# Performance work log

Measured on AMD Instinct MI355X. Metric: run time of the kernel, lower is better.

Reference implementation:

```python
"""Hybrid decoder trunk: DEPTH layers, each a single pre-RMSNorm, adaLN-modulated mixer sub-layer.

Each layer runs two parallel token mixers on the same normalised, modulated input:
  A) multi-scale retention (RetNet) in chunkwise-recurrent form, with xPos-style rotation,
     per-head GroupNorm and a SiLU output gate;
  B) sliding-window (128) grouped-query softmax attention with learned per-head sinks
     (gpt-oss), NoPE, computed on banded 128-query blocks, with a SiLU output gate.
One combined input projection provides every branch's q/k/v/gate columns plus the two merge
gates. Each branch is projected to D_MODEL, merged by per-channel sigmoid gates, then sent
through one output projection and added to the residual scaled by the adaLN gate.

Inputs:  x (BATCH, SEQ, D_MODEL) float32, c (BATCH, D_MODEL) float32, per-layer weights
         stacked on a leading DEPTH axis.
Output:  (BATCH, SEQ, D_MODEL).
"""
import jax, jax.numpy as jnp
from jax import lax

D_MODEL = 2048
BATCH = 2
SEQ = 4096
DEPTH = 4

RET_HEADS = 8
RET_QK_DIM = D_MODEL // 16
RET_V_DIM = 2 * RET_QK_DIM
RET_QK_WIDTH = RET_HEADS * RET_QK_DIM
RET_V_WIDTH = RET_HEADS * RET_V_DIM
RET_CHUNK = 128
RET_ROT_BASE = 10000.0
SWA_HEAD_DIM = 64
SWA_Q_HEADS = D_MODEL // SWA_HEAD_DIM
SWA_KV_HEADS = 8
SWA_Q_WIDTH = SWA_Q_HEADS * SWA_HEAD_DIM
SWA_KV_WIDTH = SWA_KV_HEADS * SWA_HEAD_DIM
SWA_WINDOW = 128
SWA_BLOCK = 128
IN_SPLITS = (RET_QK_WIDTH, RET_QK_WIDTH, RET_V_WIDTH, RET_V_WIDTH,
             SWA_Q_WIDTH, SWA_KV_WIDTH, SWA_KV_WIDTH, SWA_Q_WIDTH,
             D_MODEL, D_MODEL)
IN_WIDTH = sum(IN_SPLITS)
EPS = 1e-6


def rms_norm(x, w):
    xf = x.astype(jnp.float32)
    y = xf * lax.rsqrt(jnp.mean(xf * xf, axis=-1, keepdims=True) + EPS)
    return (y * w.astype(jnp.float32)).astype(x.dtype)


def rotate(x, pos):
    """RetNet theta-rotation (rotate-half form). x (B,S,H,d) float32, pos (S,) float32."""
    half = x.shape[-1] // 2
    inv = 1.0 / (RET_ROT_BASE ** jnp.linspace(0.0, 1.0, half, dtype=jnp.float32))
    ang = pos[:, None] * inv[None, :]
    cos = jnp.cos(ang)[None, :, None, :]
    sin = jnp.sin(ang)[None, :, None, :]
    x1, x2 = x[..., :half], x[..., half:]
    return jnp.concatenate([x1 * cos - x2 * sin, x2 * cos + x1 * sin], axis=-1)


def retention(q, k, v):
    """Chunkwise-recurrent multi-scale retention. q,k (B,S,H,dk), v (B,S,H,dv), float32."""
    b, s, h, _ = q.shape
    nc = s // RET_CHUNK
    log_g = jnp.log1p(-jnp.exp2(-5.0 - jnp.arange(h, dtype=jnp.float32)))
    idx = jnp.arange(RET_CHUNK, dtype=jnp.float32)
    rel = idx[:, None] - idx[None, :]
    decay = jnp.where(rel >= 0, jnp.exp(log_g[:, None, None] * jnp.maximum(rel, 0.0)), 0.0)
    xi = jnp.exp(log_g[None, :] * (idx[:, None] + 1.0))[None, :, :, None]
    zeta = jnp.exp(log_g[None, :] * (RET_CHUNK - 1.0 - idx[:, None]))[None, :, :, None]
    g_chunk = jnp.exp(log_g * RET_CHUNK)[None, :, None, None]

    def to_chunks(t):
        return jnp.moveaxis(t.reshape(b, nc, RET_CHUNK, h, t.shape[-1]), 1, 0)

    def step(state, inp):
        qc, kc, vc = inp
        scores = jnp.einsum('bnhd,bmhd->bhnm', qc, kc) * decay
        inner = jnp.einsum('bhnm,bmhe->bnhe', scores, vc)
        cross = jnp.einsum('bnhd,bhde->bnhe', qc, state) * xi
        new_state = state * g_chunk + jnp.einsum('bmhd,bmhe->bhde', kc * zeta, vc)
        return new_state, inner + cross

    s0 = jnp.zeros((b, h, q.shape[-1], v.shape[-1]), jnp.float32)
    _, out = lax.scan(step, s0, (to_chunks(q), to_chunks(k), to_chunks(v)))
    return jnp.moveaxis(out, 0, 1).reshape(b, s, h, v.shape[-1])


def sliding_window_attention(q, k, v, sinks):
    """Banded causal GQA with per-head sinks. q (B,S,Hq,dh), k,v (B,S,Hkv,dh) -> (B,S,Hq*dh)."""
    b, s, hq, dh = q.shape
    hkv = k.shape[2]
    g = hq // hkv
    nb = s // SWA_BLOCK
    qb = q.reshape(b, nb, SWA_BLOCK, hkv, g, dh)

    def band(t):
        tb = t.reshape(b, nb, SWA_BLOCK, hkv, dh)
        prev = jnp.pad(tb, ((0, 0), (1, 0), (0, 0), (0, 0), (0, 0)))[:, :-1]
        return jnp.concatenate([prev, tb], axis=2)

    kb, vb = band(k), band(v)
    scores = jnp.einsum('bnqhgd,bnkhd->bnhgqk', qb, kb).astype(jnp.float32) * (dh ** -0.5)
    qi = jnp.arange(SWA_BLOCK)[:, None]
    ki = jnp.arange(2 * SWA_BLOCK)[None, :]
    dist = qi + SWA_BLOCK - ki
    in_window = (dist >= 0) & (dist < SWA_WINDOW)
    not_first = (jnp.arange(nb) > 0)[:, None, None]
    allowed = in_window[None] & (not_first | (ki >= SWA_BLOCK)[None])
    scores = jnp.where(allowed[None, :, None, None], scores, -jnp.inf)
    sink = sinks.astype(jnp.float32).reshape(hkv, g)[None, None, :, :, None, None]
    m = jnp.maximum(jnp.max(scores, axis=-1, keepdims=True), sink)
    p = jnp.exp(scores - m)
    probs = (p / (jnp.sum(p, axis=-1, keepdims=True) + jnp.exp(sink - m))).astype(v.dtype)
    out = jnp.einsum('bnhgqk,bnkhd->bnqhgd', probs, vb)
    return out.reshape(b, s, hq * dh)


def hybrid_layer(x, c_act, pos, norm_w, ada_w, ada_b, w_in, ret_gn_w, sinks, w_ret_o, w_swa_o, w_out):
    b, s, _ = x.shape
    shift, scale, gate = jnp.split(c_act @ ada_w + ada_b, 3, axis=-1)
    u = rms_norm(x, norm_w) * (1.0 + scale[:, None, :]) + shift[:, None, :]
    proj = u @ w_in
    offsets = []
    acc = 0
    for w in IN_SPLITS[:-1]:
        acc += w
        offsets.append(acc)
    rq, rk, rv, rg, sq, sk, sv, sg, mg_ret, mg_swa = jnp.split(proj, offsets, axis=-1)

    rq = rotate(rq.reshape(b, s, RET_HEADS, RET_QK_DIM).astype(jnp.float32), pos)
    rk = rotate(rk.reshape(b, s, RET_HEADS, RET_QK_DIM).astype(jnp.float32), pos) * (RET_QK_DIM ** -0.5)
    rv = rv.reshape(b, s, RET_HEADS, RET_V_DIM).astype(jnp.float32)
    r = retention(rq, rk, rv)
    mu = jnp.mean(r, axis=-1, keepdims=True)
    var = jnp.mean(jnp.square(r - mu), axis=-1, keepdims=True)
    r = ((r - mu) * lax.rsqrt(var + EPS)).reshape(b, s, RET_V_WIDTH)
    r = (r * ret_gn_w.astype(jnp.float32)).astype(x.dtype) * jax.nn.silu(rg)
    ret_y = r @ w_ret_o

    a = sliding_window_attention(sq.reshape(b, s, SWA_Q_HEADS, SWA_HEAD_DIM),
                                 sk.reshape(b, s, SWA_KV_HEADS, SWA_HEAD_DIM),
                                 sv.reshape(b, s, SWA_KV_HEADS, SWA_HEAD_DIM), sinks)
    swa_y = (a * jax.nn.silu(sg)) @ w_swa_o

    merged = jax.nn.sigmoid(mg_ret) * ret_y + jax.nn.sigmoid(mg_swa) * swa_y
    return x + gate[:, None, :] * (merged @ w_out)


def setup_inputs(seed: int = 0) -> dict:
    key = jax.random.key(seed)
    ks = jax.random.split(key, 14)
    d = D_MODEL
    f32 = jnp.float32
    nrm = lambda k, shape: jax.random.normal(k, shape, f32)
    return {
        "x": nrm(ks[0], (BATCH, SEQ, d)),
        "c": nrm(ks[1], (BATCH, d)),
        "norm_w": 1.0 + 0.02 * nrm(ks[2], (DEPTH, d)),
        "ada_w": nrm(ks[3], (DEPTH, d, 3 * d)) * (0.5 * d ** -0.5),
        "ada_b": 0.01 * nrm(ks[4], (DEPTH, 3 * d)),
        "w_in": nrm(ks[5], (DEPTH, d, IN_WIDTH)) * (d ** -0.5),
        "ret_gn_w": 1.0 + 0.02 * nrm(ks[6], (DEPTH, RET_V_WIDTH)),
        "attn_sinks": nrm(ks[7], (DEPTH, SWA_Q_HEADS)),
        "w_ret_o": nrm(ks[8], (DEPTH, RET_V_WIDTH, d)) * (RET_V_WIDTH ** -0.5),
        "w_swa_o": nrm(ks[9], (DEPTH, SWA_Q_WIDTH, d)) * (SWA_Q_WIDTH ** -0.5),
        "w_out": nrm(ks[10], (DEPTH, d, d)) * (d ** -0.5),
        "final_norm_w": 1.0 + 0.02 * nrm(ks[11], (d,)),
    }


def reference(x, c, norm_w, ada_w, ada_b, w_in, ret_gn_w, attn_sinks, w_ret_o, w_swa_o, w_out, final_norm_w):
    c_act = jax.nn.silu(c)
    pos = jnp.arange(x.shape[1], dtype=jnp.float32)
    h = x
    for l in range(DEPTH):
        h = hybrid_layer(h, c_act, pos, norm_w[l], ada_w[l], ada_b[l], w_in[l], ret_gn_w[l],
                         attn_sinks[l], w_ret_o[l], w_swa_o[l], w_out[l])
    return rms_norm(h, final_norm_w)
```

## Files before the change

kernel.hip:

```cpp
#include <hip/hip_runtime.h>
#include <hip/hip_cooperative_groups.h>
#include <cstdio>
#include <cstdint>
namespace cg = cooperative_groups;

#define LAS __attribute__((address_space(3)))
typedef _Float16 half_t;
typedef _Float16 h8 __attribute__((ext_vector_type(8)));
typedef _Float16 h4 __attribute__((ext_vector_type(4)));
typedef short s4v __attribute__((ext_vector_type(4)));
typedef float f32x4 __attribute__((ext_vector_type(4)));
typedef short s8v __attribute__((ext_vector_type(8)));
constexpr bool INPROJ_BF16 = true;
constexpr bool TAIL_BF16 = true;
__device__ __forceinline__ half_t op16(float f, bool bf) { return bf ? __builtin_bit_cast(half_t, (__bf16)f) : (half_t)f; }

constexpr int SEQ = 4096, NTOK = 8192, DM = 2048, NIN = 15360, DEPTH = 4;
constexpr int C_RQ = 0, C_RK = 1024, C_RV = 2048, C_RG = 4096, C_SQ = 6144, C_SK = 8192, C_SV = 8704, C_SG = 9216, C_MR = 11264, C_MS = 13312;
constexpr float EPS = 1e-6f;
constexpr size_t SZ_WIN = (size_t)NIN * DM * 2, SZ_WMRG = (size_t)DM * 4096 * 2, SZ_WOUT = (size_t)DM * DM * 2;
constexpr size_t WS_WIN = 0;
constexpr size_t WS_WMRG = WS_WIN + DEPTH * SZ_WIN;
constexpr size_t WS_WOUT = WS_WMRG + DEPTH * SZ_WMRG;
constexpr size_t WS_MOD = WS_WOUT + DEPTH * SZ_WOUT;
// ... 177 lines not shown
        const int row0 = u.pm * 256 + wr * 64 + fr, col0 = u.pn * 256 + wc * 32 + 8 * fq;
        unsigned base = (unsigned)(row0 * NIN + col0);
        asm volatile("" : "+v"(base));
        const half_t* bp0 = P + base;
#pragma unroll
        for (int ai = 0; ai < 2; ++ai)
#pragma unroll
            for (int m = 0; m < 4; ++m) { const half_t* rowp = bp0 + (size_t)(ai * 128 + m * 16) * NIN;
                __builtin_amdgcn_sched_barrier(0);
#pragma unroll
                for (int bj = 0; bj < 2; ++bj) { const h8 ga = *(const h8*)(rowp + C_MR + bj * 128), gb = *(const h8*)(rowp + C_MS + bj * 128);
#pragma unroll
                    for (int n = 0; n < 2; ++n)
#pragma unroll
                        for (int i = 0; i < 4; ++i) { const float a = (float)ga[4 * n + i], b = (float)gb[4 * n + i];
                            acc[ai][bj][m][n][i] *= (1.f + ex2(b * -1.44269504f)) * __builtin_amdgcn_rcpf(1.f + ex2(a * -1.44269504f)); } } }
    }
    __device__ __forceinline__ void operator()(const f32x4 (&acc)[2][2][4][2], const pg8::Unit& u, int wr, int wc, int fr, int fq) const {
        const int row0 = u.pm * 256 + wr * 64 + fr, col0 = u.pn * 256 + wc * 32 + 8 * fq;
#pragma unroll
        for (int ai = 0; ai < 2; ++ai)
#pragma unroll
            for (int m = 0; m < 4; ++m) { const size_t row = (size_t)(row0 + ai * 128 + m * 16);
#pragma unroll
                for (int bj = 0; bj < 2; ++bj) { const h8 gb = *(const h8*)(P + row * NIN + col0 + C_MS + bj * 128);
                    h8 o;
#pragma unroll
                    for (int n = 0; n < 2; ++n)
#pragma unroll
                        for (int i = 0; i < 4; ++i) o[4 * n + i] = op16(acc[ai][bj][m][n][i] * __builtin_amdgcn_rcpf(1.f + ex2((float)gb[4 * n + i] * -1.44269504f)), TAIL_BF16);
                    *(h8*)(O + row * DM + col0 + bj * 128) = o; } }
    }
};
template <bool XF32>
struct EpiOut {
    static constexpr bool PERM = true, HAS_MID = false, BJ_ADJ = false, BF16 = TAIL_BF16;
    const float* xin; const float* gate; half_t* H;
    __device__ __forceinline__ void mid(f32x4 (&)[2][2][4][2], const pg8::Unit&, int, int, int, int) const {}
    __device__ __forceinline__ void operator()(const f32x4 (&acc)[2][2][4][2], const pg8::Unit& u, int wr, int wc, int fr, int fq) const {
        const int row0 = u.pm * 256 + wr * 64 + fr, col0 = u.pn * 256 + wc * 32 + 8 * fq;
        const float* gp = gate + (size_t)((u.pm * 256) >> 12) * 6144 + col0;
        f32x4 gv[2][2];
#pragma unroll
        for (int bj = 0; bj < 2; ++bj)
#pragma unroll
            for (int n = 0; n < 2; ++n) gv[bj][n] = *(const f32x4*)(gp + bj * 128 + 4 * n);
#pragma unroll
        for (int ai = 0; ai < 2; ++ai)
#pragma unroll
            for (int m = 0; m < 4; ++m) { const size_t ro = (size_t)(row0 + ai * 128 + m * 16) * DM + col0;
#pragma unroll
                for (int bj = 0; bj < 2; ++bj) {
                    f32x4 x0, x1;
                    if (XF32) { x0 = *(const f32x4*)(xin + ro + bj * 128); x1 = *(const f32x4*)(xin + ro + bj * 128 + 4); }
                    else { const h8 xh = *(const h8*)(H + ro + bj * 128); x0 = (f32x4){(float)xh[0], (float)xh[1], (float)xh[2], (float)xh[3]}; x1 = (f32x4){(float)xh[4], (float)xh[5], (float)xh[6], (float)xh[7]}; }
                    const f32x4 y0 = x0 + gv[bj][0] * acc[ai][bj][m][0], y1 = x1 + gv[bj][1] * acc[ai][bj][m][1];
                    h8 o; o[0] = (half_t)y0[0]; o[1] = (half_t)y0[1]; o[2] = (half_t)y0[2]; o[3] = (half_t)y0[3]; o[4] = (half_t)y1[0]; o[5] = (half_t)y1[1]; o[6] = (half_t)y1[2]; o[7] = (half_t)y1[3];
                    *(h8*)(H + ro + bj * 128) = o; } }
    }
};

constexpr int I_IN = 64 * (NIN / 64), I_SQ = 64 * (DM / 64), I_SMALL = 3 * I_SQ;
struct TItem { const float* src; half_t* dst; int N, ldt; bool bf; };
__device__ __forceinline__ TItem titem(const Params& p, int l, int r, int lane) {
    const float* W; half_t* WT; int N, ldt, koff = 0;
    unsigned char* ws = p.ws;
    const bool bf = (r < I_IN) ? INPROJ_BF16 : TAIL_BF16;
    if (r < I_IN) { W = p.w_in + (size_t)l * DM * NIN; N = NIN; WT = (half_t*)(ws + WS_WIN + l * SZ_WIN); ldt = DM; }
    else { r -= I_IN; N = DM;
        if (r < I_SQ) { W = p.w_ret_o + (size_t)l * DM * DM; WT = (half_t*)(ws + WS_WMRG + l * SZ_WMRG); ldt = 4096; }
        else if (r < 2 * I_SQ) { r -= I_SQ; W = p.w_swa_o + (size_t)l * DM * DM; WT = (half_t*)(ws + WS_WMRG + l * SZ_WMRG); ldt = 4096; koff = 2048; }
        else { r -= 2 * I_SQ; W = p.w_out + (size_t)l * DM * DM; WT = (half_t*)(ws + WS_WOUT + l * SZ_WOUT); ldt = DM; } }
    const int nblk = N >> 6, kb = r / nblk, nb = r - kb * nblk, k0 = kb * 32, n0 = nb * 64;
    TItem t; t.N = N; t.ldt = ldt; t.bf = bf;
    t.src = W + (size_t)(k0 + (lane >> 4)) * N + n0 + (lane & 15) * 4;
    t.dst = WT + (size_t)(n0 + (lane >> 2)) * ldt + koff + k0 + 8 * (lane & 3);
    return t;
}
__device__ __forceinline__ void tload(const TItem& t, f32x4 (&v)[8]) {
#pragma unroll
    for (int i = 0; i < 8; ++i) v[i] = *(const f32x4*)(t.src + (size_t)(4 * i) * t.N);
}
__device__ __forceinline__ void tstore(const TItem& t, const f32x4 (&v)[8], LAS float* scr, int lane) {
    const int rr = lane >> 4, c4 = (lane & 15) * 4;
#pragma unroll
    for (int i = 0; i < 8; ++i) *(LAS f32x4*)(scr + (4 * i + rr) * 68 + c4) = v[i];
    asm volatile("s_waitcnt lgkmcnt(0)" ::: "memory");
    const int c = lane & 3;
#pragma unroll
    for (int j = 0; j < 4; ++j) { const int n = (lane >> 2) + 16 * j; const LAS float* s = scr + (8 * c) * 68 + n;
        h8 o;
#pragma unroll
        for (int e = 0; e < 8; ++e) o[e] = op16(s[e * 68], t.bf);
        *(h8*)(t.dst + (size_t)(16 * j) * t.ldt) = o; }
    asm volatile("s_waitcnt lgkmcnt(0)" ::: "memory");
}
__device__ __forceinline__ void convert_range(const Params& p, int l, int lo, int hi, LAS float* scr, int gw, int NGW, int lane) {
    int it = lo + gw;
    if (it >= hi) return;
    f32x4 cur[8], nxt[8];
    TItem tc = titem(p, l, it, lane);
    tload(tc, cur);
    for (;;) {
        const int itn = it + NGW; const bool more = itn < hi;
        TItem tn = tc;
        if (more) { tn = titem(p, l, itn, lane); tload(tn, nxt); }
        tstore(tc, cur, scr, lane);
        if (!more) break;
#pragma unroll
        for (int i = 0; i < 8; ++i) cur[i] = nxt[i];
        tc = tn; it = itn;
    }
}

__device__ __forceinline__ void phase_prep(const Params& p, LAS unsigned char* lds, int tid, int wave, int lane, int G) {
    unsigned char* ws = p.ws;
    float* mod = (float*)(ws + WS_MOD);
    for (int item = blockIdx.x; item < DEPTH * 24; item += G) {
        LAS float* cact = (LAS float*)lds; LAS float* red = (LAS float*)(lds + 16384);
        __syncthreads();
        for (int i = tid; i < 4096; i += 512) { const float cv = p.c[i]; cact[i] = cv / (1.f + expf(-cv)); }
        __syncthreads();
        const int l = item / 24, cgi = item - l * 24;
        const float* W = p.ada_w + (size_t)l * DM * 6144 + cgi * 256 + lane * 4;
        f32x4 a0 = {0.f, 0.f, 0.f, 0.f}, a1 = {0.f, 0.f, 0.f, 0.f};
        const int kb = wave * 256;
        for (int k = kb; k < kb + 256; k += 8) {
            f32x4 w[8];
#pragma unroll
            for (int i = 0; i < 8; ++i) w[i] = *(const f32x4*)(W + (size_t)(k + i) * 6144);
#pragma unroll
            for (int i = 0; i < 8; ++i) { a0 += w[i] * cact[k + i]; a1 += w[i] * cact[2048 + k + i]; }
        }
        *(LAS f32x4*)(red + (wave * 2 + 0) * 256 + lane * 4) = a0;
        *(LAS f32x4*)(red + (wave * 2 + 1) * 256 + lane * 4) = a1;
        __syncthreads();
        { const int b = tid >> 8, col = tid & 255; float s = p.ada_b[l * 6144 + cgi * 256 + col];
#pragma unroll
          for (int w = 0; w < 8; ++w) s += red[(w * 2 + b) * 256 + col];
          mod[(size_t)(l * 2 + b) * 6144 + cgi * 256 + col] = s; }
    }
    __syncthreads();
    { float* rot = (float*)(ws + WS_ROT);
      for (int idx = blockIdx.x * 512 + tid; idx < SEQ * 64; idx += G * 512) { const int pos = idx >> 6, j = idx & 63;
          const float inv = 1.0f / powf(10000.f, (float)j / 63.0f); const float ang = (float)pos * inv;
          rot[idx] = cosf(ang); rot[SEQ * 64 + idx] = sinf(ang); } }
    { LAS float* scr = (LAS float*)(lds + 32768 + wave * 8704);
      const int nb = (DEPTH * 24 < G) ? DEPTH * 24 : 0;
      if ((int)blockIdx.x >= nb) { const int gwa = ((int)blockIdx.x - nb) * 8 + wave, NGA = (G - nb) * 8;
          convert_range(p, 0, 0, I_IN + I_SMALL, scr, gwa, NGA, lane);
          convert_range(p, 1, I_IN, I_IN + I_SMALL, scr, gwa, NGA, lane); }
      const int gw = blockIdx.x * 8 + wave, NGW = G * 8;
      convert_range(p, 2, I_IN, I_IN + I_SMALL, scr, gw, NGW, lane);
      convert_range(p, 3, I_IN, I_IN + I_SMALL, scr, gw, NGW, lane);
      if (G != 256) for (int l = 1; l < DEPTH; ++l) convert_range(p, l, 0, I_IN, scr, gw, NGW, lane); }
}

__device__ __forceinline__ void phase_u(const Params& p, int l, const float* xin, int wave, int lane, int G) {
    half_t* U = (half_t*)(p.ws + WS_U); const float* mod = (const float*)(p.ws + WS_MOD);
    const int gw = blockIdx.x * 8 + wave, NGW = G * 8;
    for (int row = gw; row < NTOK; row += NGW) {
        const f32x4* xr = (const f32x4*)(xin + (size_t)row * DM) + lane;
        f32x4 v[8]; float ss = 0.f;
#pragma unroll
        for (int j = 0; j < 8; ++j) { v[j] = xr[64 * j]; ss += (v[j][0] * v[j][0] + v[j][1] * v[j][1]) + (v[j][2] * v[j][2] + v[j][3] * v[j][3]); }
        ss = wave_sum(ss, lane);
        const float rinv = 1.0f / sqrtf(ss * (1.f / DM) + EPS);
        const float* mb = mod + (size_t)(l * 2 + (row >> 12)) * 6144;
#pragma unroll
        for (int j = 0; j < 8; ++j) { const int col = 4 * lane + 256 * j;
            const f32x4 nw = *(const f32x4*)(p.norm_w + l * DM + col), sh = *(const f32x4*)(mb + col), sc = *(const f32x4*)(mb + 2048 + col);
            const f32x4 uu = (v[j] * rinv) * nw * (sc + 1.f) + sh;
            h4 o; o[0] = op16(uu[0], INPROJ_BF16); o[1] = op16(uu[1], INPROJ_BF16); o[2] = op16(uu[2], INPROJ_BF16); o[3] = op16(uu[3], INPROJ_BF16);
            *(h4*)(U + (size_t)row * DM + col) = o; }
    }
}
__device__ __forceinline__ float load_hrow(const half_t* hrow, int lane, f32x4 (&v)[8]) {
    float ss = 0.f;
#pragma unroll
    for (int j = 0; j < 4; ++j) { const h8 x = *(const h8*)(hrow + 8 * lane + 512 * j);
        v[2 * j] = (f32x4){(float)x[0], (float)x[1], (float)x[2], (float)x[3]}; v[2 * j + 1] = (f32x4){(float)x[4], (float)x[5], (float)x[6], (float)x[7]};
        ss += (v[2 * j][0] * v[2 * j][0] + v[2 * j][1] * v[2 * j][1]) + (v[2 * j][2] * v[2 * j][2] + v[2 * j][3] * v[2 * j][3]);
        ss += (v[2 * j + 1][0] * v[2 * j + 1][0] + v[2 * j + 1][1] * v[2 * j + 1][1]) + (v[2 * j + 1][2] * v[2 * j + 1][2] + v[2 * j + 1][3] * v[2 * j + 1][3]); }
    return ss;
}
__device__ __forceinline__ void phase_u_h(const Params& p, int l, int wave, int lane, int G) {
    half_t* U = (half_t*)(p.ws + WS_U); const float* mod = (const float*)(p.ws + WS_MOD); const half_t* Hh = (const half_t*)(p.ws + WS_H);
    const int gw = blockIdx.x * 8 + wave, NGW = G * 8;
    for (int row = gw; row < NTOK; row += NGW) {
        f32x4 v[8];
        const float ss = wave_sum(load_hrow(Hh + (size_t)row * DM, lane, v), lane);
        const float rinv = 1.0f / sqrtf(ss * (1.f / DM) + EPS);
        const float* mb = mod + (size_t)(l * 2 + (row >> 12)) * 6144;
#pragma unroll
        for (int j = 0; j < 4; ++j) { const int col = 8 * lane + 512 * j;
            h8 o;
#pragma unroll
            for (int hh = 0; hh < 2; ++hh) { const int c = col + 4 * hh;
                const f32x4 nw = *(const f32x4*)(p.norm_w + l * DM + c), sh = *(const f32x4*)(mb + c), sc = *(const f32x4*)(mb + 2048 + c);
                const f32x4 uu = (v[2 * j + hh] * rinv) * nw * (sc + 1.f) + sh;
                o[4 * hh] = op16(uu[0], INPROJ_BF16); o[4 * hh + 1] = op16(uu[1], INPROJ_BF16); o[4 * hh + 2] = op16(uu[2], INPROJ_BF16); o[4 * hh + 3] = op16(uu[3], INPROJ_BF16); }
            *(h8*)(U + (size_t)row * DM + col) = o; }
    }
}
__device__ __forceinline__ void phase_final(const Params& p, int wave, int lane, int G) {
    const half_t* Hh = (const half_t*)(p.ws + WS_H);
    const int gw = blockIdx.x * 8 + wave, NGW = G * 8;
    for (int row = gw; row < NTOK; row += NGW) {
        f32x4 v[8];
        const float ss = wave_sum(load_hrow(Hh + (size_t)row * DM, lane, v), lane);
        const float rinv = 1.0f / sqrtf(ss * (1.f / DM) + EPS);
#pragma unroll
        for (int j = 0; j < 4; ++j)
#pragma unroll
            for (int hh = 0; hh < 2; ++hh) { const int c = 8 * lane + 512 * j + 4 * hh;
                const f32x4 nw = *(const f32x4*)(p.fnorm_w + c);
                *(f32x4*)(p.out + (size_t)row * DM + c) = (v[2 * j + hh] * rinv) * nw; }
    }
}

constexpr int KSTR = 136, VSTR = 272;
constexpr int RV_OFF = 128 * KSTR * 2;
template <bool ZETA>
__device__ __forceinline__ void ret_stage(const Params& p, LAS unsigned char* lds, int tb, int h, int c, float logg, int tid) {
    const half_t* PR = (const half_t*)(p.ws + WS_PROJ); const float* rot = (const float*)(p.ws + WS_ROT);
    LAS half_t* Ks = (LAS half_t*)lds; LAS half_t* Vs = (LAS half_t*)(lds + RV_OFF);
#pragma unroll
    for (int i = 0; i < 2; ++i) { const int id = tid + 512 * i, pos = id >> 3, ch = id & 7;
        const half_t* src = PR + (size_t)(tb + pos) * NIN + C_RK + h * 128 + ch * 8;
        const h8 x1 = *(const h8*)src, x2 = *(const h8*)(src + 64);
        const float* cp = rot + (size_t)(c * 128 + pos) * 64 + ch * 8; const float* sp = cp + SEQ * 64;
        const f32x4 c0 = *(const f32x4*)cp, c1 = *(const f32x4*)(cp + 4), s0 = *(const f32x4*)sp, s1 = *(const f32x4*)(sp + 4);
        float sc = 0.08838834764831845f; if (ZETA) sc *= __expf(logg * (float)(127 - pos));
        h8 y1, y2;
#pragma unroll
        for (int e = 0; e < 8; ++e) { const float co = e < 4 ? c0[e & 3] : c1[e & 3], si = e < 4 ? s0[e & 3] : s1[e & 3]; const float a = (float)x1[e], b = (float)x2[e];
            y1[e] = (half_t)((a * co - b * si) * sc); y2[e] = (half_t)((b * co + a * si) * sc); }
        *(LAS h8*)(Ks + pos * KSTR + ch * 8) = y1; *(LAS h8*)(Ks + pos * KSTR + 64 + ch * 8) = y2; }
#pragma unroll
    for (int i = 0; i < 8; ++i) { const int id = tid + 512 * i, pos = id >> 5, ch = id & 31;
        *(LAS h8*)(Vs + pos * VSTR + ch * 8) = *(const h8*)(PR + (size_t)(tb + pos) * NIN + C_RV + h * 256 + ch * 8); }
}

__device__ __forceinline__ void ret_kv_item(const Params& p, LAS unsigned char* lds, int item, int tid, int wave, int lane) {
    const int b = item >> 8, h = (item >> 5) & 7, c = item & 31, tb = b * SEQ + c * 128;
    const float logg = ret_logg(h);
    ret_stage<true>(p, lds, tb, h, c, logg, tid);
    __syncthreads();
    const LAS half_t* Ks = (const LAS half_t*)lds; const LAS half_t* Vs = (const LAS half_t*)(lds + RV_OFF);
    const int g = lane >> 4, r = lane & 15, q = (lane & 15) >> 2, pp = lane & 3;
    h8 a[4];
#pragma unroll
    for (int ks = 0; ks < 4; ++ks) { const LAS half_t* ap = Ks + (ks * 32 + g * 8 + q) * KSTR + wave * 16 + 4 * pp; a[ks] = cat8(tr_read(ap), tr_read(ap + 4 * KSTR)); }
    half_t* KV = (half_t*)(p.ws + WS_KV) + (size_t)item * 32768;
#pragma unroll 4
    for (int dvt = 0; dvt < 16; ++dvt) {
        f32x4 acc = {0.f, 0.f, 0.f, 0.f};
#pragma unroll
        for (int ks = 0; ks < 4; ++ks) { const LAS half_t* bp = Vs + (ks * 32 + g * 8 + q) * VSTR + dvt * 16 + 4 * pp; const h8 bf = cat8(tr_read(bp), tr_read(bp + 4 * VSTR));
            acc = __builtin_amdgcn_mfma_f32_16x16x32_f16(a[ks], bf, acc, 0, 0, 0); }
        h4 kvh; kvh[0] = (half_t)acc[0]; kvh[1] = (half_t)acc[1]; kvh[2] = (half_t)acc[2]; kvh[3] = (half_t)acc[3];
        *(h4*)(KV + (size_t)(((dvt * 4 + (wave >> 1)) * 64 + (((wave & 1) * 2 + (g >> 1)) * 16 + r)) * 8 + 4 * (g & 1))) = kvh;
    }
    __syncthreads();
}

__device__ __forceinline__ void phase_scan(const Params& p, int tid, int G) {
    const h4* KV = (const h4*)(p.ws + WS_KV); h4* ST = (h4*)(p.ws + WS_ST);
    for (int e4 = blockIdx.x * 512 + tid; e4 < 16 * 8192; e4 += G * 512) {
        const int bh = e4 >> 13, off = e4 & 8191; const float gch = __expf(ret_logg(bh & 7) * 128.f);
        f32x4 s = {0.f, 0.f, 0.f, 0.f};
#pragma unroll 8
        for (int c = 0; c < 31; ++c) { const h4 kvh = KV[(size_t)(bh * 32 + c) * 8192 + off]; const f32x4 kv = {(float)kvh[0], (float)kvh[1], (float)kvh[2], (float)kvh[3]}; s = s * gch + kv;
            h4 o; o[0] = (half_t)s[0]; o[1] = (half_t)s[1]; o[2] = (half_t)s[2]; o[3] = (half_t)s[3];
            ST[(size_t)(bh * 32 + c + 1) * 8192 + off] = o; }
    }
}

__device__ __forceinline__ void ret_out_item(const Params& p, int l, LAS unsigned char* lds, int item, int tid, int wave, int lane) {
    const int b = item >> 8, h = (item >> 5) & 7, c = item & 31, tb = b * SEQ + c * 128;
    const float logg = ret_logg(h);
    const half_t* PR = (const half_t*)(p.ws + WS_PROJ); const float* rot = (const float*)(p.ws + WS_ROT);
    const LAS half_t* Ks = (const LAS half_t*)lds; const LAS half_t* Vs = (const LAS half_t*)(lds + RV_OFF);
    const int g = lane >> 4, r = lane & 15, q = (lane & 15) >> 2, pp = lane & 3;
    const int ntile = wave < 4 ? wave : 11 - wave;
    const int n0 = ntile * 16, nq = n0 + r, tok = tb + nq;
    h8 xq[4]; f32x4 rc[2][2], rs[2][2];
#pragma unroll
    for (int ks = 0; ks < 4; ++ks) xq[ks] = *(const h8*)(PR + (size_t)tok * NIN + C_RQ + h * 128 + ks * 32 + g * 8);
#pragma unroll
    for (int ks = 0; ks < 2; ++ks) { const float* cp = rot + (size_t)(c * 128 + nq) * 64 + ks * 32 + g * 8; const float* sp = cp + SEQ * 64;
        rc[ks][0] = *(const f32x4*)cp; rc[ks][1] = *(const f32x4*)(cp + 4); rs[ks][0] = *(const f32x4*)sp; rs[ks][1] = *(const f32x4*)(sp + 4); }
    ret_stage<false>(p, lds, tb, h, c, logg, tid);
    h8 qf[4], qx[4];
    { const float xi = __expf(logg * (float)(nq + 1));
#pragma unroll
      for (int ks = 0; ks < 2; ++ks) {
#pragma unroll
          for (int e = 0; e < 8; ++e) { const float co = e < 4 ? rc[ks][0][e & 3] : rc[ks][1][e & 3], si = e < 4 ? rs[ks][0][e & 3] : rs[ks][1][e & 3]; const float a = (float)xq[ks][e], bb = (float)xq[ks + 2][e];
              const float y1 = a * co - bb * si, y2 = bb * co + a * si;
              qf[ks][e] = (half_t)y1; qf[ks + 2][e] = (half_t)y2; qx[ks][e] = (half_t)(y1 * xi); qx[ks + 2][e] = (half_t)(y2 * xi); } } }
    f32x4 o[16];
#pragma unroll
    for (int i = 0; i < 16; ++i) o[i] = (f32x4){0.f, 0.f, 0.f, 0.f};
    if (c > 0) {
        const half_t* Sp = (const half_t*)(p.ws + WS_ST) + (size_t)item * 32768;
#pragma unroll
        for (int dvt = 0; dvt < 16; ++dvt) {
#pragma unroll
            for (int ks = 0; ks < 4; ++ks) { const h8 af = *(const h8*)(Sp + (size_t)(((dvt * 4 + ks) * 64 + lane) * 8));
                o[dvt] = __builtin_amdgcn_mfma_f32_16x16x32_f16(af, qx[ks], o[dvt], 0, 0, 0); } }
    }
    __syncthreads();
#pragma unroll
    for (int pr = 0; pr < 4; ++pr) {
        if (2 * pr <= ntile) {
            f32x4 s0 = {0.f, 0.f, 0.f, 0.f}, s1 = {0.f, 0.f, 0.f, 0.f};
#pragma unroll
            for (int ks = 0; ks < 4; ++ks) { const h8 a0 = *(const LAS h8*)(Ks + (32 * pr + r) * KSTR + ks * 32 + g * 8), a1 = *(const LAS h8*)(Ks + (32 * pr + 16 + r) * KSTR + ks * 32 + g * 8);
                s0 = __builtin_amdgcn_mfma_f32_16x16x32_f16(a0, qf[ks], s0, 0, 0, 0); s1 = __builtin_amdgcn_mfma_f32_16x16x32_f16(a1, qf[ks], s1, 0, 0, 0); }
            h8 bp;
#pragma unroll
            for (int e = 0; e < 4; ++e) { const int d0 = nq - (32 * pr + 4 * g + e), d1 = d0 - 16;
                bp[e] = (half_t)(d0 >= 0 ? s0[e] * __expf(logg * (float)d0) : 0.f); bp[4 + e] = (half_t)(d1 >= 0 ? s1[e] * __expf(logg * (float)d1) : 0.f); }
#pragma unroll
            for (int dvt = 0; dvt < 16; ++dvt) { const LAS half_t* vp = Vs + (32 * pr + 4 * g + q) * VSTR + dvt * 16 + 4 * pp;
                const h8 af = cat8(tr_read(vp), tr_read(vp + 16 * VSTR));
                o[dvt] = __builtin_amdgcn_mfma_f32_16x16x32_f16(af, bp, o[dvt], 0, 0, 0); }
        }
    }
    float sum = 0.f;
#pragma unroll
    for (int i = 0; i < 16; ++i) sum += (o[i][0] + o[i][1]) + (o[i][2] + o[i][3]);
    sum += shx(sum, lane, 16); sum += shx(sum, lane, 32);
    const float mu = sum * (1.f / 256.f);
    float vs = 0.f;
#pragma unroll
    for (int i = 0; i < 16; ++i) { o[i] = o[i] - mu; vs += (o[i][0] * o[i][0] + o[i][1] * o[i][1]) + (o[i][2] * o[i][2] + o[i][3] * o[i][3]); }
    vs += shx(vs, lane, 16); vs += shx(vs, lane, 32);
    const float rstd = 1.0f / sqrtf(vs * (1.f / 256.f) + EPS);
    half_t* RA = (half_t*)(p.ws + WS_RA);
#pragma unroll
    for (int dvt = 0; dvt < 16; ++dvt) { const int col = h * 256 + dvt * 16 + 4 * g;
        const f32x4 gw = *(const f32x4*)(p.gn_w + l * DM + col); const h4 rg = *(const h4*)(PR + (size_t)tok * NIN + C_RG + col);
        h4 y;
#pragma unroll
        for (int e = 0; e < 4; ++e) y[e] = op16(o[dvt][e] * rstd * gw[e] * siluf((float)rg[e]), TAIL_BF16);
        *(h4*)(RA + (size_t)tok * 4096 + col) = y; }
    __syncthreads();
}

constexpr int SSTR = 72; constexpr int SV_OFF = 272 * SSTR * 2;
__device__ __forceinline__ void swa_item(const Params& p, int l, LAS unsigned char* lds, int item, int tid, int wave, int lane) {
    const int b = item >> 8, nb = (item >> 3) & 31, kvh = item & 7, tb = b * SEQ + nb * 128;
    const half_t* PR = (const half_t*)(p.ws + WS_PROJ);
    LAS half_t* Ks = (LAS half_t*)lds; LAS half_t* Vs = (LAS half_t*)(lds + SV_OFF);
    const h8 z8 = {0, 0, 0, 0, 0, 0, 0, 0};
    const int g = lane >> 4, r = lane & 15, q = (lane & 15) >> 2, pp = lane & 3;
    const int tok = tb + wave * 16 + r;
    h8 qfa[4][2];
#pragma unroll
    for (int gi = 0; gi < 4; ++gi)
#pragma unroll
        for (int ks = 0; ks < 2; ++ks) qfa[gi][ks] = *(const h8*)(PR + (size_t)tok * NIN + C_SQ + (kvh * 4 + gi) * 64 + ks * 32 + g * 8);
#pragma unroll
    for (int i = 0; i < 4; ++i) { const int id = tid + 512 * i, row = id >> 3, ch = id & 7;
        h8 kk = z8, vv = z8;
        if (nb > 0 || row >= 128) { const half_t* src = PR + (size_t)(tb - 128 + row) * NIN + kvh * 64 + ch * 8; kk = *(const h8*)(src + C_SK); vv = *(const h8*)(src + C_SV); }
        *(LAS h8*)(Ks + row * SSTR + ch * 8) = kk; *(LAS h8*)(Vs + row * SSTR + ch * 8) = vv; }
    if (tid < 128) { const int row = 256 + (tid >> 3), ch = tid & 7; *(LAS h8*)(Ks + row * SSTR + ch * 8) = z8; *(LAS h8*)(Vs + row * SSTR + ch * 8) = z8; }
    __syncthreads();
    half_t* RA = (half_t*)(p.ws + WS_RA);
#pragma unroll
    for (int gi = 0; gi < 4; ++gi) {
        const int hq = kvh * 4 + gi;
        __builtin_amdgcn_sched_barrier(0);
        h8 qf[2]; qf[0] = qfa[gi][0]; qf[1] = qfa[gi][1];
        f32x4 s[9];
#pragma unroll
        for (int t = 0; t < 9; ++t) { s[t] = (f32x4){0.f, 0.f, 0.f, 0.f};
#pragma unroll
            for (int ks = 0; ks < 2; ++ks) { const h8 a = *(const LAS h8*)(Ks + ((wave + t) * 16 + r) * SSTR + ks * 32 + g * 8);
                s[t] = __builtin_amdgcn_mfma_f32_16x16x32_f16(a, qf[ks], s[t], 0, 0, 0); } }
        const float SC2 = 0.125f * 1.44269504f;
        const float sink2 = p.sinks[l * 32 + hq] * 1.44269504f;
        const int rg4 = r - 4 * g;
        float m = sink2;
#pragma unroll
        for (int t = 0; t < 9; ++t) { const bool tile_ok = (nb > 0) || (wave + t >= 8);
#pragma unroll
            for (int e = 0; e < 4; ++e) { bool ok = tile_ok; if (t == 0) ok = ok && (rg4 < e); if (t == 8) ok = ok && (rg4 >= e);
                const float v = ok ? s[t][e] * SC2 : -INFINITY; s[t][e] = v; m = fmaxf(m, v); } }
        m = fmaxf(m, shx(m, lane, 16)); m = fmaxf(m, shx(m, lane, 32));
        float ls = 0.f;
#pragma unroll
        for (int t = 0; t < 9; ++t)
#pragma unroll
            for (int e = 0; e < 4; ++e) { const float pv = ex2(s[t][e] - m); s[t][e] = pv; ls += pv; }
        ls += shx(ls, lane, 16); ls += shx(ls, lane, 32);
        ls += ex2(sink2 - m);
        const float inv = __builtin_amdgcn_rcpf(ls);
        f32x4 o[4];
#pragma unroll
        for (int i = 0; i < 4; ++i) o[i] = (f32x4){0.f, 0.f, 0.f, 0.f};
#pragma unroll
        for (int pr = 0; pr < 5; ++pr) {
            h8 bp;
#pragma unroll
            for (int e = 0; e < 4; ++e) { bp[e] = (half_t)s[2 * pr][e]; bp[4 + e] = (pr < 4) ? (half_t)s[(pr < 4) ? 2 * pr + 1 : 0][e] : (half_t)0.f; }
#pragma unroll
            for (int mt = 0; mt < 4; ++mt) { const LAS half_t* vp = Vs + ((wave + 2 * pr) * 16 + 4 * g + q) * SSTR + mt * 16 + 4 * pp;
                const h8 af = cat8(tr_read(vp), tr_read(vp + 16 * SSTR));
                o[mt] = __builtin_amdgcn_mfma_f32_16x16x32_f16(af, bp, o[mt], 0, 0, 0); }
        }
#pragma unroll
        for (int mt = 0; mt < 4; ++mt) { const int col = hq * 64 + mt * 16 + 4 * g;
            const h4 sg = *(const h4*)(PR + (size_t)tok * NIN + C_SG + col);
            h4 y;
#pragma unroll
            for (int e = 0; e < 4; ++e) y[e] = op16(o[mt][e] * inv * siluf((float)sg[e]), TAIL_BF16);
            *(h4*)(RA + (size_t)tok * 4096 + 2048 + col) = y; }
    }
    __syncthreads();
}

#define XB_TMO      128
#define XB_XCNT(j)  (256  + 64 * (j))
#define XB_XSUB(j)  (1280 + 64 * (j))
#define XB_XGEN(j)  (2304 + 64 * (j))
#define XB_TOP      3328
#define XB_TOPGEN   3392
#define XCD_BAR_WORDS 3456
#define XB_SPIN_CAP (1u << 18)

__device__ __forceinline__ unsigned xb_ld(unsigned* p)              { return __hip_atomic_load(p, __ATOMIC_RELAXED, __HIP_MEMORY_SCOPE_AGENT); }
__device__ __forceinline__ unsigned xb_add(unsigned* p, unsigned v) { return __hip_atomic_fetch_add(p, v, __ATOMIC_RELAXED, __HIP_MEMORY_SCOPE_AGENT); }
__device__ __forceinline__ unsigned xb_xcc_id() { return (unsigned)__builtin_amdgcn_s_getreg((3 << 11) | 20) & 0xFu; }
#define XB_SPIN(cond, bar) do { unsigned _sp = 0; while (cond) { __builtin_amdgcn_s_sleep(1); \
    if ((++_sp & 255u) == 0u) { if (xb_ld(&(bar)[XB_TMO])) break; if (_sp > XB_SPIN_CAP) { atomicAdd(&(bar)[XB_TMO], 1u); break; } } } } while (0)

struct XcdBarrier {
    unsigned* bar; unsigned x;
    volatile LAS unsigned* st;
};

__device__ __forceinline__ XcdBarrier xcd_barrier_post(unsigned* bar, volatile LAS unsigned* st) {
    XcdBarrier b; b.bar = bar; b.x = xb_xcc_id(); b.st = st;
    if (threadIdx.x == 0) (void)xb_add(&bar[XB_XCNT(b.x)], 1u);
    return b;
}
__device__ __forceinline__ void xcd_barrier_complete(unsigned* bar, unsigned x, unsigned& nloc, unsigned& nx) {
    const unsigned G = gridDim.x * gridDim.y * gridDim.z;
    unsigned sum, cnt, mine, sp = 0u;
    for (;;) {
        sum = 0u; cnt = 0u; mine = 0u;
#pragma unroll
        for (unsigned j = 0; j < 16; ++j) { const unsigned c = xb_ld(&bar[XB_XCNT(j)]); sum += c; cnt += (c > 0u) ? 1u : 0u; mine = (j == x) ? c : mine; }
        if (sum == G) break;
        __builtin_amdgcn_s_sleep(1);
        if ((++sp & 255u) == 0u) { if (xb_ld(&bar[XB_TMO])) break; if (sp > XB_SPIN_CAP) { atomicAdd(&bar[XB_TMO], 1u); break; } }
    }
    nloc = mine > 0u ? mine : 1u; nx = cnt > 0u ? cnt : 1u;
}

__device__ __forceinline__ void xcd_barrier(const XcdBarrier& b) {
    asm volatile("s_waitcnt vmcnt(0)" ::: "memory");
    __syncthreads();
    if (threadIdx.x == 0) {
        unsigned* bar = b.bar;
        __builtin_amdgcn_s_waitcnt(0);
        unsigned nloc = b.st[0], nx = b.st[1];
        if (nloc == 0u) { xcd_barrier_complete(bar, b.x, nloc, nx); b.st[0] = nloc; b.st[1] = nx; }
        const unsigned old = xb_add(&bar[XB_XSUB(b.x)], 1u);
        const unsigned gen = old / nloc;
        if (old + 1u == (gen + 1u) * nloc) {
            __builtin_amdgcn_fence(__ATOMIC_RELEASE, "agent");
            asm volatile("s_waitcnt vmcnt(0)" ::: "memory");
            const unsigned og = xb_add(&bar[XB_TOP], 1u);
            const unsigned tg = og / nx;
            if (og + 1u == (tg + 1u) * nx) xb_add(&bar[XB_TOPGEN], 1u);
            else XB_SPIN(xb_ld(&bar[XB_TOPGEN]) == tg, bar);
            __builtin_amdgcn_fence(__ATOMIC_ACQUIRE, "agent");
            xb_add(&bar[XB_XGEN(b.x)], 1u);
            asm volatile("s_waitcnt vmcnt(0)" ::: "memory");
        } else {
            XB_SPIN(xb_ld(&bar[XB_XGEN(b.x)]) == gen, bar);
            __builtin_amdgcn_fence(__ATOMIC_ACQUIRE, "agent");
            asm volatile("s_waitcnt vmcnt(0)" ::: "memory");
        }
    }
    __syncthreads();
}

__global__ void __launch_bounds__(512, 2) hybrid_fwd(Params p) {
    extern __shared__ __attribute__((aligned(16))) unsigned char shm[];
    LAS unsigned char* lds = (LAS unsigned char*)shm;
    cg::grid_group grid = cg::this_grid();
    const int tid = threadIdx.x, G = gridDim.x;
    unsigned char* ws = p.ws;
    volatile LAS unsigned* ctlw = (volatile LAS unsigned*)(lds + 131072);
    if (tid < 64) ctlw[tid] = 0u;
    __syncthreads();
    const XcdBarrier xbar = xcd_barrier_post((unsigned*)(ws + WS_BAR), ctlw + 8);
#define GRID_BAR() xcd_barrier(xbar)

#define LAUNDER() int t2 = tid; asm volatile("" : "+v"(t2)); const int w2 = __builtin_amdgcn_readfirstlane(t2 >> 6), l2 = t2 & 63; (void)w2; (void)l2;
    { LAUNDER(); phase_prep(p, lds, t2, w2, l2, G); }
    if (G == 0x7fffffff) grid.sync();
    GRID_BAR();
    for (int l = 0; l < DEPTH; ++l) {
        { LAUNDER(); if (l == 0) phase_u(p, 0, p.x, w2, l2, G); else phase_u_h(p, l, w2, l2, G); }
        GRID_BAR();
        { LAUNDER();
          const bool side = (G == 256) && (l + 1 < DEPTH); const int GG = side ? 240 : G;
          if ((int)blockIdx.x < GG) {
              pg8::Gemm gm{(const half_t*)(ws + WS_U), (const half_t*)(ws + WS_WIN + l * SZ_WIN), NTOK, NIN, DM}; pg8::StaticOrder S; S.init(NTOK, NIN, GG, blockIdx.x);
              EpiProj E{(half_t*)(ws + WS_PROJ)}; pg8::gemm_phase<EpiProj>(lds, gm, S, E, t2);
          } else {
              convert_range(p, l + 1, 0, I_IN, (LAS float*)(lds + w2 * 8704), ((int)blockIdx.x - GG) * 8 + w2, (G - GG) * 8, l2);
          } }
        GRID_BAR();
        { LAUNDER(); for (int it = blockIdx.x; it < 1024; it += G) { if (it < 512) swa_item(p, l, lds, it, t2, w2, l2); else ret_kv_item(p, lds, it - 512, t2, w2, l2); } }
        GRID_BAR();
        { LAUNDER(); phase_scan(p, t2, G); }
        GRID_BAR();
        { LAUNDER(); for (int it = blockIdx.x; it < 512; it += G) ret_out_item(p, l, lds, it, t2, w2, l2); }
        GRID_BAR();
        { LAUNDER(); pg8::Gemm gm{(const half_t*)(ws + WS_RA), (const half_t*)(ws + WS_WMRG + l * SZ_WMRG), NTOK, DM, 4096}; pg8::StaticOrder S; S.init(NTOK, DM, G, blockIdx.x);
          EpiMerge E{(const half_t*)(ws + WS_PROJ), (half_t*)(ws + WS_MRG)}; pg8::gemm_phase<EpiMerge>(lds, gm, S, E, t2); }
        GRID_BAR();
        { LAUNDER(); pg8::Gemm gm{(const half_t*)(ws + WS_MRG), (const half_t*)(ws + WS_WOUT + l * SZ_WOUT), NTOK, DM, DM}; pg8::StaticOrder S; S.init(NTOK, DM, G, blockIdx.x);
          const float* gatep = (const float*)(ws + WS_MOD) + (size_t)l * 2 * 6144 + 4096;
          if (l == 0) { EpiOut<true> E{p.x, gatep, (half_t*)(ws + WS_H)}; pg8::gemm_phase<EpiOut<true>>(lds, gm, S, E, t2); }
          else { EpiOut<false> E{nullptr, gatep, (half_t*)(ws + WS_H)}; pg8::gemm_phase<EpiOut<false>>(lds, gm, S, E, t2); } }
        GRID_BAR();
    }
    { LAUNDER(); phase_final(p, w2, l2, G); }
}

extern "C" void kernel_launch(void* const* d_in, const int* in_sizes, int n_in, void* d_out, int out_size, void* d_ws, size_t ws_size, hipStream_t stream) {
    static int grid = 0;
    if (grid == 0) {
        if (n_in != 12 || out_size != NTOK * DM || ws_size < WS_END) { fprintf(stderr, "kernel_launch: unexpected shapes / workspace (%d inputs, out %d, ws %zu < %zu)\n", n_in, out_size, ws_size, (size_t)WS_END); grid = -1; return; }
        int dev = 0, cus = 0, per_cu = 0;
        (void)hipGetDevice(&dev);
        (void)hipDeviceGetAttribute(&cus, hipDeviceAttributeMultiprocessorCount, dev);
        if (hipFuncSetAttribute((const void*)hybrid_fwd, hipFuncAttributeMaxDynamicSharedMemorySize, LDS_BYTES) != hipSuccess) { fprintf(stderr, "kernel_launch: hipFuncSetAttribute failed\n"); grid = -1; return; }
        if (hipOccupancyMaxActiveBlocksPerMultiprocessor(&per_cu, (const void*)hybrid_fwd, 512, LDS_BYTES) != hipSuccess || per_cu < 1) { fprintf(stderr, "kernel_launch: occupancy query failed (%d)\n", per_cu); per_cu = 1; }
        (void)hipGetLastError();
        grid = cus * per_cu;
        fprintf(stderr, "kernel_launch: grid %d (%d CUs x %d)\n", grid, cus, per_cu);
    }
    if (grid < 0) return;
    Params p{};
    p.x = (const float*)d_in[0]; p.c = (const float*)d_in[1]; p.norm_w = (const float*)d_in[2]; p.ada_w = (const float*)d_in[3]; p.ada_b = (const float*)d_in[4];
    p.w_in = (const float*)d_in[5]; p.gn_w = (const float*)d_in[6]; p.sinks = (const float*)d_in[7]; p.w_ret_o = (const float*)d_in[8]; p.w_swa_o = (const float*)d_in[9];
    p.w_out = (const float*)d_in[10]; p.fnorm_w = (const float*)d_in[11]; p.out = (float*)d_out; p.ws = (unsigned char*)d_ws;
    if (hipMemsetAsync((unsigned char*)d_ws + WS_BAR, 0, 16384, stream) != hipSuccess) { fprintf(stderr, "kernel_launch: memset of barrier words failed\n"); return; }
    void* args[] = {&p};
    hipError_t e = hipLaunchCooperativeKernel((const void*)hybrid_fwd, dim3(grid), dim3(512), args, LDS_BYTES, stream);
    if (e != hipSuccess) fprintf(stderr, "kernel_launch: cooperative launch failed: %s (grid %d)\n", hipGetErrorString(e), grid);
}
```

Before: 3.678 ms.

## Defer last-layer small weight conversion to side blocks and specialize SWA masking

With a 256-block grid, converting layer 3's small weights moves out of the prep phase and onto the 16 side blocks during the layer-3 input-projection GEMM, which previously used the full grid. The SWA softmax is templated on whether the block is the first one of the sequence, so interior blocks skip the per-tile validity mask. The scale is folded into an FMA inside the exponent, and the max is taken on unscaled scores. This shortens the serial prep phase and trims ALU work in attention, at the cost of 16 fewer GEMM blocks in the final layer's input projection.

```diff
diff --git a/kernel.hip b/kernel.hip
--- a/kernel.hip
+++ b/kernel.hip
@@ -353,7 +353,7 @@
           convert_range(p, 1, I_IN, I_IN + I_SMALL, scr, gwa, NGA, lane); }
       const int gw = blockIdx.x * 8 + wave, NGW = G * 8;
       convert_range(p, 2, I_IN, I_IN + I_SMALL, scr, gw, NGW, lane);
-      convert_range(p, 3, I_IN, I_IN + I_SMALL, scr, gw, NGW, lane);
+      if (G != 256) convert_range(p, 3, I_IN, I_IN + I_SMALL, scr, gw, NGW, lane);
       if (G != 256) for (int l = 1; l < DEPTH; ++l) convert_range(p, l, 0, I_IN, scr, gw, NGW, lane); }
 }
 
@@ -552,6 +552,7 @@
 }
 
 constexpr int SSTR = 72; constexpr int SV_OFF = 272 * SSTR * 2;
+template <bool FIRST>
 __device__ __forceinline__ void swa_item(const Params& p, int l, LAS unsigned char* lds, int item, int tid, int wave, int lane) {
     const int b = item >> 8, nb = (item >> 3) & 31, kvh = item & 7, tb = b * SEQ + nb * 128;
     const half_t* PR = (const half_t*)(p.ws + WS_PROJ);
@@ -586,18 +587,26 @@
         const float SC2 = 0.125f * 1.44269504f;
         const float sink2 = p.sinks[l * 32 + hq] * 1.44269504f;
         const int rg4 = r - 4 * g;
-        float m = sink2;
-#pragma unroll
-        for (int t = 0; t < 9; ++t) { const bool tile_ok = (nb > 0) || (wave + t >= 8);
-#pragma unroll
-            for (int e = 0; e < 4; ++e) { bool ok = tile_ok; if (t == 0) ok = ok && (rg4 < e); if (t == 8) ok = ok && (rg4 >= e);
-                const float v = ok ? s[t][e] * SC2 : -INFINITY; s[t][e] = v; m = fmaxf(m, v); } }
-        m = fmaxf(m, shx(m, lane, 16)); m = fmaxf(m, shx(m, lane, 32));
+#pragma unroll
+        for (int e = 0; e < 4; ++e) { s[0][e] = (rg4 < e) ? s[0][e] : -INFINITY; s[8][e] = (rg4 >= e) ? s[8][e] : -INFINITY; }
+        if (FIRST) {
+#pragma unroll
+            for (int t = 0; t < 9; ++t) { const bool tile_ok = (wave + t >= 8);
+#pragma unroll
+                for (int e = 0; e < 4; ++e) s[t][e] = tile_ok ? s[t][e] : -INFINITY; }
+        }
+        float mr = -INFINITY;
+#pragma unroll
+        for (int t = 0; t < 9; ++t)
+#pragma unroll
+            for (int e = 0; e < 4; ++e) mr = fmaxf(mr, s[t][e]);
+        mr = fmaxf(mr, shx(mr, lane, 16)); mr = fmaxf(mr, shx(mr, lane, 32));
+        const float m = fmaxf(mr * SC2, sink2);
         float ls = 0.f;
 #pragma unroll
         for (int t = 0; t < 9; ++t)
 #pragma unroll
-            for (int e = 0; e < 4; ++e) { const float pv = ex2(s[t][e] - m); s[t][e] = pv; ls += pv; }
+            for (int e = 0; e < 4; ++e) { const float pv = ex2(__builtin_fmaf(s[t][e], SC2, -m)); s[t][e] = pv; ls += pv; }
         ls += shx(ls, lane, 16); ls += shx(ls, lane, 32);
         ls += ex2(sink2 - m);
         const float inv = __builtin_amdgcn_rcpf(ls);
@@ -713,15 +722,16 @@
         { LAUNDER(); if (l == 0) phase_u(p, 0, p.x, w2, l2, G); else phase_u_h(p, l, w2, l2, G); }
         GRID_BAR();
         { LAUNDER();
-          const bool side = (G == 256) && (l + 1 < DEPTH); const int GG = side ? 240 : G;
+          const bool side = (G == 256); const int GG = side ? 240 : G;
           if ((int)blockIdx.x < GG) {
               pg8::Gemm gm{(const half_t*)(ws + WS_U), (const half_t*)(ws + WS_WIN + l * SZ_WIN), NTOK, NIN, DM}; pg8::StaticOrder S; S.init(NTOK, NIN, GG, blockIdx.x);
               EpiProj E{(half_t*)(ws + WS_PROJ)}; pg8::gemm_phase<EpiProj>(lds, gm, S, E, t2);
           } else {
-              convert_range(p, l + 1, 0, I_IN, (LAS float*)(lds + w2 * 8704), ((int)blockIdx.x - GG) * 8 + w2, (G - GG) * 8, l2);
+              if (l + 1 < DEPTH) convert_range(p, l + 1, 0, I_IN, (LAS float*)(lds + w2 * 8704), ((int)blockIdx.x - GG) * 8 + w2, (G - GG) * 8, l2);
+              else convert_range(p, l, I_IN, I_IN + I_SMALL, (LAS float*)(lds + w2 * 8704), ((int)blockIdx.x - GG) * 8 + w2, (G - GG) * 8, l2);
           } }
         GRID_BAR();
-        { LAUNDER(); for (int it = blockIdx.x; it < 1024; it += G) { if (it < 512) swa_item(p, l, lds, it, t2, w2, l2); else ret_kv_item(p, lds, it - 512, t2, w2, l2); } }
+        { LAUNDER(); for (int it = blockIdx.x; it < 1024; it += G) { if (it < 512) { if (((it >> 3) & 31) == 0) swa_item<true>(p, l, lds, it, t2, w2, l2); else swa_item<false>(p, l, lds, it, t2, w2, l2); } else ret_kv_item(p, lds, it - 512, t2, w2, l2); } }
         GRID_BAR();
         { LAUNDER(); phase_scan(p, t2, G); }
         GRID_BAR();
```

Measured after the change: 3.635 ms. Within noise of the previous version (-1.2%).
